# Kernel optimization log

Hardware: AMD Instinct MI355X
Metric: run time of the kernel (lower is better)

Reference implementation:

```python
"""Two-layer hybrid decoder trunk (interleaved + parallel token mixers, adaLN conditioning).

Layer 0 (even): one combined input projection -> [pool channels | q | k | v | SiLU gate];
  mixer A = causal multi-scale pooling (windows 2/4/8/16 over 4 channel groups, pool - identity,
  per-group linear map, per-channel scale), mixer B = strictly causal stick-breaking attention
  (16 heads x 64, no softmax, no positional encoding, swept in 128-query blocks). Branch outputs are
  concatenated, multiplied by SiLU(gate) and sent through one output projection.
Layer 1 (odd): mixer C = short gated convolution y = B * conv3(C * h), times SiLU(gate), output projection.
Every layer: x <- x + (1 + g_c) * Mixer(RMSNorm(x) * (1 + s_c) + m_c), where (m_c, s_c, g_c) come from the
per-sequence conditioning vector c. Final RMSNorm.

Inputs: x (BATCH, SEQ, D_MODEL) float32, c (BATCH, D_MODEL) float32, plus parameters.
Output: (BATCH, SEQ, D_MODEL).
"""
import jax, jax.numpy as jnp
from jax import lax
import numpy as np

D_MODEL = 1024
BATCH = 8
SEQ = 4096
DEPTH = 2

EXPAND = 2
D_INNER = EXPAND * D_MODEL
D_POOL = D_INNER // 2
D_SB = D_INNER - D_POOL
POOL_WINDOWS = (2, 4, 8, 16)
N_POOL_GROUPS = len(POOL_WINDOWS)
POOL_GROUP = D_POOL // N_POOL_GROUPS
SB_HEAD_DIM = 64
SB_HEADS = D_SB // SB_HEAD_DIM
SB_BLOCK = 128
CONV_WIDTH = 3
D_CONV = D_INNER
D_IN_EVEN = D_POOL + 3 * D_SB + D_INNER
D_IN_ODD = 3 * D_CONV + D_INNER
N_EVEN = (DEPTH + 1) // 2
N_ODD = DEPTH // 2
EPS = 1e-6


def rmsnorm(x, g):
    xf = x.astype(jnp.float32)
    y = xf * lax.rsqrt(jnp.mean(xf * xf, axis=-1, keepdims=True) + EPS)
    return (y * g.astype(jnp.float32)).astype(x.dtype)


def adaln_params(c, w, b):
    m = jax.nn.silu(c) @ w + b
    shift, scale, gate = jnp.split(m, 3, axis=-1)
    return shift[:, None, :], scale[:, None, :], gate[:, None, :]


def pool_mixer(u, w_grp, scale):
    bsz, s, _ = u.shape
    uf = u.astype(jnp.float32)
    cs = jnp.cumsum(uf, axis=1)
    pos = jnp.arange(s, dtype=jnp.float32)
    outs = []
    for gi, w in enumerate(POOL_WINDOWS):
        sl = slice(gi * POOL_GROUP, (gi + 1) * POOL_GROUP)
        cg = cs[..., sl]
        prev = jnp.pad(cg, ((0, 0), (w, 0), (0, 0)))[:, :s]
        count = jnp.minimum(pos + 1.0, float(w))[None, :, None]
        outs.append((cg - prev) / count - uf[..., sl])
    p = jnp.stack(outs, axis=2).astype(u.dtype)
    y = jnp.einsum('bsgc,gcd->bsgd', p, w_grp).reshape(bsz, s, D_POOL)
    return y * scale


def stick_breaking_attention(q, k, v):
    bsz, s, _, _ = q.shape
    qh, kh, vh = (jnp.swapaxes(t, 1, 2) for t in (q, k, v))
    inv_sqrt = 1.0 / np.sqrt(SB_HEAD_DIM).astype(np.float32)
    outs = []
    for blk in range(s // SB_BLOCK):
        q0 = blk * SB_BLOCK
        end = q0 + SB_BLOCK
        qb = qh[:, :, q0:end]
        kb = kh[:, :, :end]
        vb = vh[:, :, :end]
        z = jnp.einsum('bhqd,bhkd->bhqk', qb, kb).astype(jnp.float32) * inv_sqrt
        q_pos = jnp.arange(q0, end)[:, None]
        k_pos = jnp.arange(end)[None, :]
        causal = k_pos < q_pos
        log_fail = jnp.where(causal, -jax.nn.softplus(z), 0.0)
        after = lax.cumsum(log_fail, axis=3, reverse=True) - log_fail
        a = jnp.where(causal, jnp.exp(jax.nn.log_sigmoid(z) + after), 0.0)
        outs.append(jnp.einsum('bhqk,bhkd->bhqd', a.astype(vb.dtype), vb))
    o = jnp.concatenate(outs, axis=2)
    return jnp.swapaxes(o, 1, 2).reshape(bsz, s, SB_HEADS * SB_HEAD_DIM)


def even_mixer(h, w_in, pool_w, pool_scale, w_out):
    bsz, s, _ = h.shape
    proj = h @ w_in
    u_pool, q, k, v, gate = jnp.split(
        proj, [D_POOL, D_POOL + D_SB, D_POOL + 2 * D_SB, D_POOL + 3 * D_SB], axis=-1)
    y_pool = pool_mixer(u_pool, pool_w, pool_scale)
    shp = (bsz, s, SB_HEADS, SB_HEAD_DIM)
    y_sb = stick_breaking_attention(q.reshape(shp), k.reshape(shp), v.reshape(shp))
    y = jnp.concatenate([y_pool, y_sb], axis=-1) * jax.nn.silu(gate)
    return y @ w_out


def odd_mixer(h, w_in, conv_w, conv_b, w_out):
    s = h.shape[1]
    proj = h @ w_in
    gb, gc, u, gate = jnp.split(proj, [D_CONV, 2 * D_CONV, 3 * D_CONV], axis=-1)
    u = gc * u
    up = jnp.pad(u, ((0, 0), (CONV_WIDTH - 1, 0), (0, 0)))
    conv = conv_b + sum(up[:, j:j + s] * conv_w[j] for j in range(CONV_WIDTH))
    y = gb * conv * jax.nn.silu(gate)
    return y @ w_out


def setup_inputs(seed: int = 0) -> dict:
    key = jax.random.key(seed)
    ks = jax.random.split(key, 16)
    f32 = jnp.float32
    D = D_MODEL
    nrm = lambda k, shp, sc: jax.random.normal(k, shp, f32) * sc
    return {
        "x": nrm(ks[0], (BATCH, SEQ, D), 1.0),
        "c": nrm(ks[1], (BATCH, D), 1.0),
        "norm_g": 1.0 + nrm(ks[2], (DEPTH, D), 0.02),
        "ada_w": nrm(ks[3], (DEPTH, D, 3 * D), 0.1 * D ** -0.5),
        "ada_b": nrm(ks[4], (DEPTH, 3 * D), 0.01),
        "even_w_in": nrm(ks[5], (N_EVEN, D, D_IN_EVEN), D ** -0.5),
        "pool_w": nrm(ks[6], (N_EVEN, N_POOL_GROUPS, POOL_GROUP, POOL_GROUP), POOL_GROUP ** -0.5),
        "pool_scale": 1.0 + nrm(ks[7], (N_EVEN, D_POOL), 0.02),
        "even_w_out": nrm(ks[8], (N_EVEN, D_INNER, D), D_INNER ** -0.5),
        "odd_w_in": nrm(ks[9], (N_ODD, D, D_IN_ODD), D ** -0.5),
        "conv_w": nrm(ks[10], (N_ODD, CONV_WIDTH, D_CONV), CONV_WIDTH ** -0.5),
        "conv_b": nrm(ks[11], (N_ODD, D_CONV), 0.01),
        "odd_w_out": nrm(ks[12], (N_ODD, D_INNER, D), D_INNER ** -0.5),
        "final_g": 1.0 + nrm(ks[13], (D,), 0.02),
    }


def reference(x, c, norm_g, ada_w, ada_b, even_w_in, pool_w, pool_scale, even_w_out,
              odd_w_in, conv_w, conv_b, odd_w_out, final_g):
    for i in range(DEPTH):
        shift, scale, gate = adaln_params(c, ada_w[i], ada_b[i])
        h = rmsnorm(x, norm_g[i]) * (1.0 + scale) + shift
        j = i // 2
        if i % 2 == 0:
            y = even_mixer(h, even_w_in[j], pool_w[j], pool_scale[j], even_w_out[j])
        else:
            y = odd_mixer(h, odd_w_in[j], conv_w[j], conv_b[j], odd_w_out[j])
        x = x + ((1.0 + gate) * y).astype(x.dtype)
    return rmsnorm(x, final_g)
```

## Files before the change

### kernel.hip

```cpp
#include <hip/hip_runtime.h>
#include <hip/hip_cooperative_groups.h>
#include <cstdio>
#include <cstdint>
namespace pg8 {
#define PG8_LAS __attribute__((address_space(3)))
typedef unsigned short bf16_t;
typedef short bf16x8 __attribute__((ext_vector_type(8)));
typedef float f32x4 __attribute__((ext_vector_type(4)));
typedef unsigned u32x4 __attribute__((ext_vector_type(4)));
constexpr int BM = 256, BK = 64, HALF = 128, HTB = HALF * BK * 2  , STAGE_BYTES = 8 * HTB, NXCD = 8, WGM = 8;

__host__ __device__ __forceinline__ int lds_byte(int r, int c) { const int st = (r >> 4) * 2 + (c >> 5), rr = r & 15, cc = c & 31, ob = rr * 64 + cc * 2; return st * 1024 + (ob ^ (((ob >> 9) & 1) << 5)); }
__host__ __device__ __forceinline__ void stage_rc(int b, int& R, int& C) { const int st = b / 1024, sb = b % 1024, swz = sb ^ (((sb >> 9) & 1) << 5); R = (st >> 1) * 16 + swz / 64; C = (st & 1) * 32 + (swz % 64) / 2; }
__host__ __device__ __forceinline__ int perm32(int rho) { const int n = rho >> 4, i = rho & 15; return 8 * (i >> 2) + 4 * n + (i & 3); }

struct Unit { int pm, pn; };
struct Gemm { const bf16_t* A; const bf16_t* Bt; int M, N, K; };

struct StaticOrder {
    int nM, nN, nwg, G, c;
    __host__ __device__ void init(int M, int N, int G_, int c_) { nM = M / BM; nN = N / BM; nwg = nM * nN; G = G_; c = c_; }
    __host__ __device__ bool next(int i, Unit& u) const {
        const long L = (long)i * G + c; if (L >= nwg) return false;
        int wgid = (int)L; { const int q = nwg / NXCD, r = nwg % NXCD, xcd = wgid % NXCD, off = wgid / NXCD; wgid = (xcd < r ? xcd * (q + 1) : r * (q + 1) + (xcd - r) * q) + off; }
        const int nig = WGM * nN, gid = wgid / nig, fm = gid * WGM, gsz = (nM - fm) < WGM ? (nM - fm) : WGM;
        u.pm = fm + ((wgid % nig) % gsz); u.pn = (wgid % nig) / gsz; return true;
    }
    __device__ __forceinline__ void a_ready(const Unit&) const {}
    __device__ __forceinline__ void done(const Unit&) const {}
};
__device__ __forceinline__ unsigned cvt_pk_bf16(float lo, float hi) { unsigned r; asm volatile("v_cvt_pk_bf16_f32 %0, %1, %2" : "=v"(r) : "v"(lo), "v"(hi)); return r; }
template <class Epi, class Sched, bool ALIGN_EPI = false, bool SP2 = false>
__device__ __forceinline__ void gemm_phase(PG8_LAS unsigned char* lds, const Gemm g, const Sched& S, const Epi& E) {
    const int tid = threadIdx.x, wid = __builtin_amdgcn_readfirstlane(tid >> 6), lane = tid & 63, wr = wid >> 2, wc = wid & 3, fr = lane & 15, fq = lane >> 4;
    const int K = g.K, nt = K / BK;
    unsigned voffA[2], voffB[2];
#pragma unroll
    for (int i = 0; i < 2; ++i) { int R, C; stage_rc(tid * 16 + i * 8192, R, C); const int Rb = Epi::PERM ? ((R & ~31) + perm32(R & 31)) : R;
        voffA[i] = (unsigned)(R * K + C) * 2u; voffB[i] = (unsigned)(Rb * K + C) * 2u; }
    const size_t kstep = (size_t)(BK * 2);
    const size_t hstep = (size_t)HALF * K * 2;
    const size_t tstep = 2 * hstep;
    const unsigned ldsw = (unsigned)wid * 1024u;
    const int aoff = lds_byte(wr * 64 + fr, fq * 8), boff = lds_byte(wc * 32 + fr, fq * 8);
#define PG8_SA(b, h) (((b) * 2 + (h)) * HTB)
#define PG8_SB(b, h) ((4 + (b) * 2 + (h)) * HTB)
#define PG8_STAGE(bufoff, gbase, voff) do { _Pragma("unroll") for (int _i = 0; _i < 2; ++_i) \
        __builtin_amdgcn_global_load_lds((const unsigned*)((const char*)(gbase) + (voff)[_i]), (PG8_LAS unsigned*)(lds + (bufoff) + ldsw + _i * 8192), 16, 0, 0); } while (0)
#define PG8_LDA(dst, b, h) do { _Pragma("unroll") for (int m = 0; m < 4; ++m) _Pragma("unroll") for (int k = 0; k < 2; ++k) dst[m][k] = *(const PG8_LAS bf16x8*)(lds + PG8_SA(b, h) + aoff + m * 2048 + k * 1024); } while (0)
#define PG8_LDB(dst, b, h) do { _Pragma("unroll") for (int n = 0; n < 2; ++n) _Pragma("unroll") for (int k = 0; k < 2; ++k) dst[n][k] = *(const PG8_LAS bf16x8*)(lds + PG8_SB(b, h) + boff + n * 2048 + k * 1024); } while (0)
#define PG8_MMA(ai, bj, At, Bt) do { __builtin_amdgcn_s_setprio(1); _Pragma("unroll") for (int m = 0; m < 4; ++m) _Pragma("unroll") for (int n = 0; n < 2; ++n) _Pragma("unroll") for (int k = 0; k < 2; ++k) \
        acc[ai][bj][m][n] = __builtin_amdgcn_mfma_f32_16x16x32_bf16(Bt[n][k], At[m][k], acc[ai][bj][m][n], 0, 0, 0); __builtin_amdgcn_s_setprio(0); } while (0)
#define PG8_WAIT_V(n) asm volatile("s_waitcnt vmcnt(" #n ")" ::: "memory")
#define PG8_WAIT_L(n) asm volatile("s_waitcnt lgkmcnt(" #n ")" ::: "memory")
#define PG8_BAR __builtin_amdgcn_s_barrier()
#define PG8_SCHED __builtin_amdgcn_sched_barrier(0)
    Unit cur, nxt; int ui = 0;
    if (!S.next(0, cur)) return;
    f32x4 acc[2][2][4][2];
#pragma unroll
    for (int a = 0; a < 2; ++a)
#pragma unroll
        for (int b = 0; b < 2; ++b)
#pragma unroll
            for (int m = 0; m < 4; ++m)
#pragma unroll
                for (int n = 0; n < 2; ++n) acc[a][b][m][n] = (f32x4){0.f, 0.f, 0.f, 0.f};
    bf16x8 At[4][2], B0[2][2], B1[2][2];
    const char* cA = (const char*)g.A + (size_t)cur.pm * tstep; const char* cB = (const char*)g.Bt + (size_t)cur.pn * tstep;
    S.a_ready(cur);
    if constexpr (SP2) {
        PG8_STAGE(PG8_SB(0, 0), cB, voffB); PG8_STAGE(PG8_SB(0, 1), cB + hstep, voffB); PG8_STAGE(PG8_SA(0, 0), cA, voffA); PG8_STAGE(PG8_SA(0, 1), cA + hstep, voffA);
        if (wr == 1) PG8_BAR;
        PG8_WAIT_V(2); PG8_BAR;
        PG8_STAGE(PG8_SB(1, 0), cB + kstep, voffB); PG8_STAGE(PG8_SA(1, 0), cA + kstep, voffA); PG8_STAGE(PG8_SB(1, 1), cB + hstep + kstep, voffB);
        PG8_WAIT_V(6); PG8_BAR;
    } else {
        PG8_STAGE(PG8_SB(0, 0), cB, voffB); PG8_STAGE(PG8_SA(0, 0), cA, voffA); PG8_STAGE(PG8_SB(0, 1), cB + hstep, voffB); PG8_STAGE(PG8_SA(0, 1), cA + hstep, voffA);
        if (wr == 1) PG8_BAR;
        PG8_WAIT_V(4); PG8_BAR;
        PG8_STAGE(PG8_SB(1, 0), cB + kstep, voffB); PG8_STAGE(PG8_SA(1, 0), cA + kstep, voffA); PG8_STAGE(PG8_SB(1, 1), cB + hstep + kstep, voffB);
        PG8_WAIT_V(6); PG8_BAR;
    }
    for (;;) {
        const bool has_next = S.next(ui + 1, nxt);
        const char* nA = has_next ? (const char*)g.A + (size_t)nxt.pm * tstep : cA; const char* nB = has_next ? (const char*)g.Bt + (size_t)nxt.pn * tstep : cB;
        for (int t = 0; t < nt; t += 2) {
            const bool last = (t == nt - 2);
            const char* a1 = cA + (size_t)(t + 1) * kstep;
            const char* a2 = last ? nA : cA + (size_t)(t + 2) * kstep; const char* b2 = last ? nB : cB + (size_t)(t + 2) * kstep;
            const char* a3 = a2 + kstep; const char* b3 = b2 + kstep;
            if (last && has_next) S.a_ready(nxt);
            if constexpr (SP2) {
            PG8_LDB(B0, 0, 0); PG8_LDB(B1, 0, 1); PG8_SCHED; PG8_LDA(At, 0, 0); PG8_STAGE(PG8_SA(1, 1), a1 + hstep, voffA);
            PG8_WAIT_V(8); PG8_WAIT_L(0); PG8_BAR; PG8_MMA(0, 0, At, B0); PG8_MMA(0, 1, At, B1); PG8_BAR; PG8_SCHED;
            PG8_LDA(At, 0, 1); PG8_STAGE(PG8_SB(0, 0), b2, voffB); PG8_STAGE(PG8_SB(0, 1), b2 + hstep, voffB); PG8_STAGE(PG8_SA(0, 0), a2, voffA);
            PG8_WAIT_V(8); PG8_WAIT_L(0); PG8_BAR; PG8_MMA(1, 0, At, B0); PG8_MMA(1, 1, At, B1); PG8_BAR; PG8_SCHED;
            PG8_LDB(B0, 1, 0); PG8_LDB(B1, 1, 1); PG8_SCHED; PG8_LDA(At, 1, 0); PG8_STAGE(PG8_SA(0, 1), a2 + hstep, voffA);
            PG8_WAIT_V(8); PG8_WAIT_L(0); PG8_BAR; PG8_MMA(0, 0, At, B0); PG8_MMA(0, 1, At, B1); PG8_BAR; PG8_SCHED;
            PG8_LDA(At, 1, 1); PG8_STAGE(PG8_SB(1, 0), b3, voffB); PG8_STAGE(PG8_SB(1, 1), b3 + hstep, voffB); PG8_STAGE(PG8_SA(1, 0), a3, voffA);
            PG8_WAIT_V(8); PG8_WAIT_L(0); PG8_BAR; PG8_MMA(1, 0, At, B0); PG8_MMA(1, 1, At, B1); PG8_BAR; PG8_SCHED;
            } else {
            PG8_LDB(B0, 0, 0); PG8_SCHED; PG8_LDA(At, 0, 0); PG8_STAGE(PG8_SA(1, 1), a1 + hstep, voffA);
            PG8_WAIT_L(8); PG8_BAR; PG8_WAIT_L(0); PG8_MMA(0, 0, At, B0); PG8_BAR; PG8_SCHED;
            PG8_LDB(B1, 0, 1); PG8_STAGE(PG8_SB(0, 0), b2, voffB);
            PG8_BAR; PG8_WAIT_L(0); PG8_MMA(0, 1, At, B1); PG8_BAR;
            PG8_LDA(At, 0, 1); PG8_STAGE(PG8_SA(0, 0), a2, voffA);
            PG8_BAR; PG8_WAIT_L(0); PG8_MMA(1, 0, At, B0); PG8_BAR; PG8_SCHED;
            PG8_STAGE(PG8_SB(0, 1), b2 + hstep, voffB);
            PG8_WAIT_V(6); PG8_BAR; PG8_MMA(1, 1, At, B1); PG8_BAR;
            PG8_LDB(B0, 1, 0); PG8_SCHED; PG8_LDA(At, 1, 0); PG8_STAGE(PG8_SA(0, 1), a2 + hstep, voffA);
            PG8_WAIT_L(8); PG8_BAR; PG8_WAIT_L(0); PG8_MMA(0, 0, At, B0); PG8_BAR; PG8_SCHED;
            PG8_LDB(B1, 1, 1); PG8_STAGE(PG8_SB(1, 0), b3, voffB);
            PG8_BAR; PG8_WAIT_L(0); PG8_MMA(0, 1, At, B1); PG8_BAR;
            PG8_LDA(At, 1, 1); PG8_STAGE(PG8_SA(1, 0), a3, voffA);
            PG8_BAR; PG8_WAIT_L(0); PG8_MMA(1, 0, At, B0); PG8_BAR; PG8_SCHED;
            PG8_STAGE(PG8_SB(1, 1), b3 + hstep, voffB);
            PG8_WAIT_V(6); PG8_BAR; PG8_MMA(1, 1, At, B1); PG8_BAR;
            }
        }
        if constexpr (ALIGN_EPI) { if (wr == 0) PG8_BAR; }
        if constexpr (!Epi::AFTER_DRAIN) { E(acc, cur, wr, wc, fr, fq); S.done(cur); }
        if (!has_next) break;
#pragma unroll
        for (int a = 0; a < 2; ++a)
#pragma unroll
            for (int b = 0; b < 2; ++b)
#pragma unroll
                for (int m = 0; m < 4; ++m)
#pragma unroll
                    for (int n = 0; n < 2; ++n) acc[a][b][m][n] = (f32x4){0.f, 0.f, 0.f, 0.f};
        cur = nxt; cA = nA; cB = nB; ++ui;
        if constexpr (ALIGN_EPI) { if (wr == 1) PG8_BAR; }
    }
    PG8_WAIT_V(0);
    if constexpr (!ALIGN_EPI) { if (wr == 0) PG8_BAR; }
    PG8_BAR;
    if constexpr (Epi::AFTER_DRAIN) { E.fused(acc, cur, wr, wc, fr, fq, lds, wid, lane); S.done(cur); }
#undef PG8_SA
#undef PG8_SB
#undef PG8_STAGE
#undef PG8_LDA
#undef PG8_LDB
#undef PG8_MMA
#undef PG8_WAIT_V
#undef PG8_WAIT_L
#undef PG8_BAR
#undef PG8_SCHED
}
}
#define XB_TMO      128
#define XB_XCNT(j)  (256  + 64 * (j))
#define XB_XSUB(j)  (1280 + 64 * (j))
#define XB_XGEN(j)  (2304 + 64 * (j))
#define XB_TOP      3328
#define XB_TOPGEN   3392
#define XCD_BAR_WORDS 3456
#define XB_SPIN_CAP (1u << 18)
#define LAS __attribute__((address_space(3)))

__device__ __forceinline__ unsigned xb_ld(unsigned* p)              { return __hip_atomic_load(p, __ATOMIC_RELAXED, __HIP_MEMORY_SCOPE_AGENT); }
__device__ __forceinline__ unsigned xb_add(unsigned* p, unsigned v) { return __hip_atomic_fetch_add(p, v, __ATOMIC_RELAXED, __HIP_MEMORY_SCOPE_AGENT); }
__device__ __forceinline__ unsigned xb_xcc_id() { return (unsigned)__builtin_amdgcn_s_getreg((3 << 11) | 20) & 0xFu; }
#define XB_SPIN(cond, bar) do { unsigned _sp = 0; while (cond) { __builtin_amdgcn_s_sleep(1); \
    if ((++_sp & 255u) == 0u) { if (xb_ld(&(bar)[XB_TMO])) break; if (_sp > XB_SPIN_CAP) { atomicAdd(&(bar)[XB_TMO], 1u); break; } } } } while (0)

struct XcdBarrier {
    unsigned* bar; unsigned x;
    volatile LAS unsigned* st;
};

__device__ __forceinline__ XcdBarrier xcd_barrier_post(unsigned* bar, volatile LAS unsigned* st) {
    XcdBarrier b; b.bar = bar; b.x = xb_xcc_id(); b.st = st;
    if (threadIdx.x == 0) (void)xb_add(&bar[XB_XCNT(b.x)], 1u);
    return b;
}
__device__ __forceinline__ void xcd_barrier_complete(unsigned* bar, unsigned x, unsigned& nloc, unsigned& nx) {
    const unsigned G = gridDim.x * gridDim.y * gridDim.z;
    unsigned sum, cnt, mine, sp = 0u;
    for (;;) {
        sum = 0u; cnt = 0u; mine = 0u;
#pragma unroll
        for (unsigned j = 0; j < 16; ++j) { const unsigned c = xb_ld(&bar[XB_XCNT(j)]); sum += c; cnt += (c > 0u) ? 1u : 0u; mine = (j == x) ? c : mine; }
        if (sum == G) break;
        __builtin_amdgcn_s_sleep(1);
        if ((++sp & 255u) == 0u) { if (xb_ld(&bar[XB_TMO])) break; if (sp > XB_SPIN_CAP) { atomicAdd(&bar[XB_TMO], 1u); break; } }
    }
    nloc = mine > 0u ? mine : 1u; nx = cnt > 0u ? cnt : 1u;
}

__device__ __forceinline__ void xcd_barrier(const XcdBarrier& b) {
    asm volatile("s_waitcnt vmcnt(0)" ::: "memory");
    __syncthreads();
    if (threadIdx.x == 0) {
        unsigned* bar = b.bar;
        __builtin_amdgcn_s_waitcnt(0);
        unsigned nloc = b.st[0], nx = b.st[1];
        if (nloc == 0u) { xcd_barrier_complete(bar, b.x, nloc, nx); b.st[0] = nloc; b.st[1] = nx; }
        const unsigned old = xb_add(&bar[XB_XSUB(b.x)], 1u);
        const unsigned gen = old / nloc;
        if (old + 1u == (gen + 1u) * nloc) {
            __builtin_amdgcn_fence(__ATOMIC_RELEASE, "agent");
            asm volatile("s_waitcnt vmcnt(0)" ::: "memory");
            const unsigned og = xb_add(&bar[XB_TOP], 1u);
            const unsigned tg = og / nx;
            if (og + 1u == (tg + 1u) * nx) xb_add(&bar[XB_TOPGEN], 1u);
            else XB_SPIN(xb_ld(&bar[XB_TOPGEN]) == tg, bar);
            __builtin_amdgcn_fence(__ATOMIC_ACQUIRE, "agent");
            xb_add(&bar[XB_XGEN(b.x)], 1u);
            asm volatile("s_waitcnt vmcnt(0)" ::: "memory");
        } else {
            XB_SPIN(xb_ld(&bar[XB_XGEN(b.x)]) == gen, bar);
            __builtin_amdgcn_fence(__ATOMIC_ACQUIRE, "agent");
            asm volatile("s_waitcnt vmcnt(0)" ::: "memory");
        }
    }
    __syncthreads();
}

namespace cg = cooperative_groups;
namespace mk {
using pg8::bf16_t; using pg8::bf16x8; using pg8::f32x4; using pg8::u32x4; using pg8::Unit; using pg8::Gemm;
typedef float f32x16 __attribute__((ext_vector_type(16)));
typedef float f32x2 __attribute__((ext_vector_type(2)));
typedef unsigned u32x2 __attribute__((ext_vector_type(2)));
typedef __bf16 bf16x2_t __attribute__((ext_vector_type(2)));

constexpr int D = 1024, NB = 8, S = 4096, M = NB * S, NT = 512;
constexpr float EPS = 1e-6f, LOG2E = 1.4426950408889634f, QSCALE = 0.125f * 1.4426950408889634f;
constexpr size_t MiB = 1ull << 20;
constexpr size_t WS_MOD = 0;
constexpr size_t WS_BAR = 200704;
constexpr size_t WS_W0A = 256 * 1024;
constexpr size_t WS_WV  = WS_W0A + 10 * MiB;
constexpr size_t WS_WO0 = WS_WV + 2 * MiB;
constexpr size_t WS_WP  = WS_WO0 + 4 * MiB;
constexpr size_t WS_W1  = WS_WP + MiB / 2;
constexpr size_t WS_WO1 = WS_W1 + 16 * MiB;
constexpr size_t WS_H   = WS_WO1 + 4 * MiB;
constexpr size_t WS_BIG = WS_H + 64 * MiB;
constexpr size_t WS_U = WS_BIG, WS_Q = WS_BIG + 64 * MiB, WS_K = WS_BIG + 128 * MiB, WS_VT = WS_BIG + 192 * MiB, WS_G = WS_BIG + 256 * MiB;
constexpr size_t WS_UP = WS_BIG, WS_G1 = WS_BIG + 128 * MiB;
constexpr size_t WS_END = WS_BIG + 384 * MiB;

struct Args { const float* in[14]; float* out; unsigned char* ws; int ph_lo, ph_hi; };

#define MK_DI __device__ __forceinline__
MK_DI unsigned pk(float lo, float hi) { f32x2 v = {lo, hi}; return __builtin_bit_cast(unsigned, __builtin_convertvector(v, bf16x2_t)); }
MK_DI float bflo(unsigned w) { return __uint_as_float(w << 16); }
MK_DI float bfhi(unsigned w) { return __uint_as_float(w & 0xffff0000u); }
MK_DI float silu_f(float v) { return v * __builtin_amdgcn_rcpf(1.0f + __builtin_amdgcn_exp2f(-v * LOG2E)); }
MK_DI void unpack8(const u32x4 w, float (&f)[8]) { f[0] = bflo(w.x); f[1] = bfhi(w.x); f[2] = bflo(w.y); f[3] = bfhi(w.y); f[4] = bflo(w.z); f[5] = bfhi(w.z); f[6] = bflo(w.w); f[7] = bfhi(w.w); }
MK_DI u32x4 pack8(const float (&f)[8]) { u32x4 w; w.x = pk(f[0], f[1]); w.y = pk(f[2], f[3]); w.z = pk(f[4], f[5]); w.w = pk(f[6], f[7]); return w; }

MK_DI void p0_adaln(const float* c, const float* ada_w, const float* ada_b, float* mod, float* sm) {
    const int tid = threadIdx.x;
    for (int blk = blockIdx.x; blk < 192; blk += gridDim.x) {
        for (int i = tid; i < 8192; i += NT) sm[i] = silu_f(c[i]);
        __syncthreads();
        const int col = tid & 31, ks = tid >> 5;
        const int gcn = blk * 32 + col, l = gcn / 3072, n = gcn % 3072;
        float acc[8];
#pragma unroll
        for (int b = 0; b < 8; ++b) acc[b] = 0.f;
        const float* w = ada_w + (size_t)l * 1024 * 3072 + n;
        for (int kk0 = 0; kk0 < 64; kk0 += 16) {
            float wv[16];
#pragma unroll
            for (int u = 0; u < 16; ++u) wv[u] = w[(size_t)(ks + 16 * (kk0 + u)) * 3072];
#pragma unroll
            for (int u = 0; u < 16; ++u) {
                const int k = ks + 16 * (kk0 + u);
#pragma unroll
                for (int b = 0; b < 8; ++b) acc[b] += sm[b * 1024 + k] * wv[u];
            }
        }
        float* red = sm + 8192;
#pragma unroll
        for (int b = 0; b < 8; ++b) red[(ks * 32 + col) * 8 + b] = acc[b];
        __syncthreads();
        if (tid < 256) {
            const int cc = tid & 31, b = tid >> 5; float s = 0.f;
            for (int k2 = 0; k2 < 16; ++k2) s += red[(k2 * 32 + cc) * 8 + b];
            const int g2 = blk * 32 + cc, l2 = g2 / 3072, n2 = g2 % 3072;
            mod[(l2 * 8 + b) * 3072 + n2] = s + ada_b[l2 * 3072 + n2];
        }
        __syncthreads();
    }
}

MK_DI void p0_transpose(const Args& a, float* sm) {
    const int tid = threadIdx.x;
    unsigned char* ws = a.ws;
    for (int t = blockIdx.x; t < 1168; t += gridDim.x) {
        const float* src; bf16_t* dst; int ld, K, tn, tk, mode;
        if (t < 320)       { src = a.in[5];  ld = 6144; K = 1024; tn = t >> 2; tk = t & 3; mode = 0; dst = (bf16_t*)(ws + WS_W0A); }
        else if (t < 384)  { const int u = t - 320; src = a.in[5] + 3072; ld = 6144; K = 1024; tn = u >> 2; tk = u & 3; mode = 1; dst = (bf16_t*)(ws + WS_WV); }
        else if (t < 512)  { const int u = t - 384; src = a.in[8];  ld = 1024; K = 2048; tn = u >> 3; tk = u & 7; mode = 1; dst = (bf16_t*)(ws + WS_WO0); }
        else if (t < 528)  { const int u = t - 512, g = u >> 2; src = a.in[6] + g * 65536; ld = 256; K = 256; tn = u & 3; tk = 0; mode = 1; dst = (bf16_t*)(ws + WS_WP) + g * 65536; }
        else if (t < 1040) { const int u = t - 528; src = a.in[9];  ld = 8192; K = 1024; tn = u >> 2; tk = u & 3; mode = 2; dst = (bf16_t*)(ws + WS_W1); }
        else               { const int u = t - 1040; src = a.in[12]; ld = 1024; K = 2048; tn = u >> 3; tk = u & 7; mode = 1; dst = (bf16_t*)(ws + WS_WO1); }
        const int nn = tid & 63, n1 = tn * 64 + nn, kr = tid >> 6;
        int col;
        if (mode == 0) col = n1 < 3072 ? n1 : n1 + 1024;
        else if (mode == 1) col = n1;
        else { const int pn = n1 >> 8, bj = (n1 >> 7) & 1, wc = (n1 >> 5) & 3, n = (n1 >> 4) & 1, fq = (n1 >> 2) & 3, j = n1 & 3; col = (2 * bj + n) * 2048 + 64 * pn + 16 * wc + 4 * fq + j; }
        const float* sp = src + (size_t)(tk * 256 + kr) * ld + col;
        float v[32];
#pragma unroll
        for (int e = 0; e < 32; ++e) v[e] = sp[(size_t)(8 * e) * ld];
#pragma unroll
        for (int e = 0; e < 32; ++e) sm[nn * 257 + kr + 8 * e] = v[e];
        __syncthreads();
#pragma unroll
        for (int i = 0; i < 4; ++i) {
            const int p = tid + 512 * i, wn = p & 63, kc = (p >> 6) * 8;
            float f[8];
#pragma unroll
            for (int j = 0; j < 8; ++j) f[j] = sm[wn * 257 + kc + j];
            *(u32x4*)(dst + (size_t)(tn * 64 + wn) * K + tk * 256 + kc) = pack8(f);
        }
        __syncthreads();
    }
}

MK_DI float wave_sum(float v) {
#pragma unroll
    for (int off = 32; off >= 1; off >>= 1) v += __shfl_xor(v, off);
    return v;
}
MK_DI void p_norm_mod(const float* xin, const float* g, const float* modl, bf16_t* H) {
    const int tid = threadIdx.x, lane = tid & 63, wid = tid >> 6, stride = gridDim.x * 8;
    for (int rowa = blockIdx.x * 8 + wid; rowa < M; rowa += 2 * stride) {
        const bool ok1 = rowa + stride < M;
        int rows[2]; rows[0] = rowa; rows[1] = ok1 ? rowa + stride : rowa;
        f32x4 v[2][4];
#pragma unroll
        for (int q = 0; q < 2; ++q)
#pragma unroll
            for (int j = 0; j < 4; ++j) v[q][j] = *(const f32x4*)(xin + (size_t)rows[q] * D + 4 * lane + 256 * j);
#pragma unroll
        for (int q = 0; q < 2; ++q) {
            float ss = 0.f;
#pragma unroll
            for (int j = 0; j < 4; ++j) ss += v[q][j].x * v[q][j].x + v[q][j].y * v[q][j].y + v[q][j].z * v[q][j].z + v[q][j].w * v[q][j].w;
            ss = wave_sum(ss);
            const float rstd = rsqrtf(ss * (1.0f / 1024.0f) + EPS);
            const float* mb = modl + (rows[q] >> 12) * 3072 + 4 * lane;
            if (q == 0 || ok1) {
#pragma unroll
                for (int j = 0; j < 4; ++j) {
                    const f32x4 gv = *(const f32x4*)(g + 4 * lane + 256 * j), sh = *(const f32x4*)(mb + 256 * j), sc = *(const f32x4*)(mb + 1024 + 256 * j);
                    const f32x4 hh = (v[q][j] * rstd) * gv * (sc + 1.0f) + sh;
                    u32x2 w; w.x = pk(hh.x, hh.y); w.y = pk(hh.z, hh.w);
                    *(u32x2*)(H + (size_t)rows[q] * D + 4 * lane + 256 * j) = w;
                }
            }
        }
    }
}
MK_DI void p_final_norm(float* xo, const float* g) {
    const int tid = threadIdx.x, lane = tid & 63, wid = tid >> 6, stride = gridDim.x * 8;
    for (int rowa = blockIdx.x * 8 + wid; rowa < M; rowa += 2 * stride) {
        const bool ok1 = rowa + stride < M;
        int rows[2]; rows[0] = rowa; rows[1] = ok1 ? rowa + stride : rowa;
        f32x4 v[2][4];
#pragma unroll
        for (int q = 0; q < 2; ++q)
#pragma unroll
            for (int j = 0; j < 4; ++j) v[q][j] = *(const f32x4*)(xo + (size_t)rows[q] * D + 4 * lane + 256 * j);
#pragma unroll
        for (int q = 0; q < 2; ++q) {
            float ss = 0.f;
#pragma unroll
            for (int j = 0; j < 4; ++j) ss += v[q][j].x * v[q][j].x + v[q][j].y * v[q][j].y + v[q][j].z * v[q][j].z + v[q][j].w * v[q][j].w;
            ss = wave_sum(ss);
            const float rstd = rsqrtf(ss * (1.0f / 1024.0f) + EPS);
            if (q == 0 || ok1) {
#pragma unroll
                for (int j = 0; j < 4; ++j) { const f32x4 gv = *(const f32x4*)(g + 4 * lane + 256 * j); *(f32x4*)(xo + (size_t)rows[q] * D + 4 * lane + 256 * j) = (v[q][j] * rstd) * gv; }
            }
        }
    }
}

struct EpiProj0 {
    static constexpr bool PERM = true, AFTER_DRAIN = false;
    bf16_t *U, *Q, *Kh, *G;
    MK_DI void operator()(const f32x4 (&acc)[2][2][4][2], const Unit& u, int wr, int wc, int fr, int fq) const {
        const int reg = u.pn >> 2, row0 = u.pm * 256 + wr * 64 + fr, cb = u.pn * 256 + wc * 32 + 8 * fq;
#pragma unroll
        for (int ai = 0; ai < 2; ++ai)
#pragma unroll
            for (int m = 0; m < 4; ++m) {
                const int row = row0 + ai * 128 + m * 16;
#pragma unroll
                for (int bj = 0; bj < 2; ++bj) {
                    const int c = cb + bj * 128; f32x4 v0 = acc[ai][bj][m][0], v1 = acc[ai][bj][m][1]; bf16_t* ptr;
                    if (reg == 0) ptr = U + (size_t)row * 1024 + c;
                    else if (reg == 1) { v0 *= QSCALE; v1 *= QSCALE; ptr = Q + (size_t)row * 1024 + (c - 1024); }
                    else if (reg == 2) { const int cc = c - 2048; ptr = Kh + ((size_t)((row >> 12) * 16 + (cc >> 6)) * 4096 + (row & 4095)) * 64 + (cc & 63); }
                    else { v0.x = silu_f(v0.x); v0.y = silu_f(v0.y); v0.z = silu_f(v0.z); v0.w = silu_f(v0.w); v1.x = silu_f(v1.x); v1.y = silu_f(v1.y); v1.z = silu_f(v1.z); v1.w = silu_f(v1.w);
                           ptr = G + (size_t)row * 2048 + (c - 3072); }
                    u32x4 w; w.x = pk(v0.x, v0.y); w.y = pk(v0.z, v0.w); w.z = pk(v1.x, v1.y); w.w = pk(v1.z, v1.w);
                    *(u32x4*)ptr = w;
                }
            }
    }
};
struct EpiVt {
    static constexpr bool PERM = true, AFTER_DRAIN = false;
    bf16_t* Vt;
    MK_DI void operator()(const f32x4 (&acc)[2][2][4][2], const Unit& u, int wr, int wc, int fr, int fq) const {
        const int row0 = u.pm * 256 + wr * 64 + fr, cb = u.pn * 256 + wc * 32 + 8 * fq;
#pragma unroll
        for (int ai = 0; ai < 2; ++ai)
#pragma unroll
            for (int m = 0; m < 4; ++m) {
                const int row = row0 + ai * 128 + m * 16;
#pragma unroll
                for (int bj = 0; bj < 2; ++bj) {
                    const f32x4 v0 = acc[ai][bj][m][0], v1 = acc[ai][bj][m][1];
                    u32x4 w; w.x = pk(v0.x, v0.y); w.y = pk(v0.z, v0.w); w.z = pk(v1.x, v1.y); w.w = pk(v1.z, v1.w);
                    *(u32x4*)(Vt + (size_t)row * 32768 + cb + bj * 128) = w;
                }
            }
    }
};
struct EpiRes {
    static constexpr bool PERM = false, AFTER_DRAIN = false;
    const float* res; float* out; const float* gate;
    MK_DI void operator()(const f32x4 (&acc)[2][2][4][2], const Unit& u, int wr, int wc, int fr, int fq) const {
        const int row0 = u.pm * 256 + wr * 64 + fr, col0 = u.pn * 256 + wc * 32 + 4 * fq, b = (u.pm * 256) >> 12;
        f32x4 gv[2][2];
#pragma unroll
        for (int bj = 0; bj < 2; ++bj)
#pragma unroll
            for (int n = 0; n < 2; ++n) gv[bj][n] = *(const f32x4*)(gate + b * 3072 + col0 + bj * 128 + n * 16) + 1.0f;
#pragma unroll
        for (int ai = 0; ai < 2; ++ai)
#pragma unroll
            for (int m = 0; m < 4; ++m) {
                const size_t off = (size_t)(row0 + ai * 128 + m * 16) * 1024 + col0;
#pragma unroll
                for (int bj = 0; bj < 2; ++bj)
#pragma unroll
                    for (int n = 0; n < 2; ++n) { const size_t o = off + bj * 128 + n * 16; const f32x4 r = *(const f32x4*)(res + o); *(f32x4*)(out + o) = r + gv[bj][n] * acc[ai][bj][m][n]; }
            }
    }
};
struct EpiGate {
    static constexpr bool PERM = false, AFTER_DRAIN = false;
    bf16_t *UP, *G1;
    MK_DI void operator()(const f32x4 (&acc)[2][2][4][2], const Unit& u, int wr, int wc, int fr, int fq) const {
        const int row0 = u.pm * 256 + wr * 64 + fr, ch0 = u.pn * 64 + wc * 16 + 4 * fq;
#pragma unroll
        for (int ai = 0; ai < 2; ++ai)
#pragma unroll
            for (int m = 0; m < 4; ++m) {
                const size_t off = (size_t)(row0 + ai * 128 + m * 16) * 2048 + ch0;
                const f32x4 gb = acc[ai][0][m][0], gc = acc[ai][0][m][1], uu = acc[ai][1][m][0], gt = acc[ai][1][m][1];
                const f32x4 up = gc * uu;
                f32x4 gg; gg.x = gb.x * silu_f(gt.x); gg.y = gb.y * silu_f(gt.y); gg.z = gb.z * silu_f(gt.z); gg.w = gb.w * silu_f(gt.w);
                u32x2 w0, w1; w0.x = pk(up.x, up.y); w0.y = pk(up.z, up.w); w1.x = pk(gg.x, gg.y); w1.y = pk(gg.z, gg.w);
                *(u32x2*)(UP + off) = w0; *(u32x2*)(G1 + off) = w1;
            }
    }
};
struct EpiPool {
    static constexpr bool PERM = true, AFTER_DRAIN = false;
    bf16_t* G; const float* pscale;
    MK_DI void operator()(const f32x4 (&acc)[2][2][4][2], const Unit& u, int wr, int wc, int fr, int fq) const {
        const int row0 = (u.pm & 127) * 256 + wr * 64 + fr, cb = u.pn * 256 + wc * 32 + 8 * fq;
        f32x4 ps[2][2];
#pragma unroll
        for (int bj = 0; bj < 2; ++bj) { ps[bj][0] = *(const f32x4*)(pscale + cb + bj * 128); ps[bj][1] = *(const f32x4*)(pscale + cb + bj * 128 + 4); }
#pragma unroll
        for (int ai = 0; ai < 2; ++ai)
#pragma unroll
            for (int m = 0; m < 4; ++m) {
                const int row = row0 + ai * 128 + m * 16;
#pragma unroll
                for (int bj = 0; bj < 2; ++bj) {
                    bf16_t* ptr = G + (size_t)row * 2048 + cb + bj * 128;
                    const u32x4 gw = *(const u32x4*)ptr;
                    const f32x4 v0 = acc[ai][bj][m][0] * ps[bj][0], v1 = acc[ai][bj][m][1] * ps[bj][1];
                    u32x4 w; w.x = pk(v0.x * bflo(gw.x), v0.y * bfhi(gw.x)); w.y = pk(v0.z * bflo(gw.y), v0.w * bfhi(gw.y));
                    w.z = pk(v1.x * bflo(gw.z), v1.y * bfhi(gw.z)); w.w = pk(v1.z * bflo(gw.w), v1.w * bfhi(gw.w));
                    *(u32x4*)ptr = w;
                }
            }
    }
};
struct PoolSched {
    int G, c;
    __device__ bool next(int i, Unit& u) const { const int L = i * G + c; if (L >= 512) return false; u.pm = L; u.pn = L >> 7; return true; }
    MK_DI void a_ready(const Unit&) const {}
    MK_DI void done(const Unit&) const {}
};

MK_DI void p_pool_prep(const bf16_t* U, bf16_t* P) {
    for (int item = blockIdx.x * NT + threadIdx.x; item < 1024 * 128; item += gridDim.x * NT) {
        const int chunk = item & 127, tb = item >> 7, g = chunk >> 5, w = 2 << g, t0 = tb * 32, pos0 = t0 & 4095;
        const bf16_t* up = U + (size_t)t0 * 1024 + chunk * 8;
        bf16_t* pp = P + ((size_t)g * 32768 + t0) * 256 + (chunk & 31) * 8;
        float s[8];
#pragma unroll
        for (int i = 0; i < 8; ++i) s[i] = 0.f;
        for (int i = 1; i < w; ++i) if (pos0 - i >= 0) { float f[8]; unpack8(*(const u32x4*)(up - (ptrdiff_t)i * 1024), f);
#pragma unroll
            for (int e = 0; e < 8; ++e) s[e] += f[e]; }
        for (int tt = 0; tt < 32; ++tt) {
            float cur[8], p[8]; unpack8(*(const u32x4*)(up + (size_t)tt * 1024), cur);
            const int cnt = (pos0 + tt + 1) < w ? (pos0 + tt + 1) : w; const float inv = 1.0f / (float)cnt;
#pragma unroll
            for (int e = 0; e < 8; ++e) { s[e] += cur[e]; p[e] = s[e] * inv - cur[e]; }
            *(u32x4*)(pp + (size_t)tt * 256) = pack8(p);
            const int old = tt - (w - 1);
            if (pos0 + old >= 0) { float f[8]; unpack8(*(const u32x4*)(up + (ptrdiff_t)old * 1024), f);
#pragma unroll
                for (int e = 0; e < 8; ++e) s[e] -= f[e]; }
        }
    }
}

#define MK_MFMA32(a, b, c) __builtin_amdgcn_mfma_f32_32x32x16_bf16((a), (b), (c), 0, 0, 0)
MK_DI void p_attn(const bf16_t* Q, const bf16_t* Kh, const bf16_t* Vt, bf16_t* G) {
    const int tid = threadIdx.x, lane = tid & 63, wid = tid >> 6, r = lane & 31, h = lane >> 5;
    const int pr = (r & 0x13) | ((r & 4) << 1) | ((r & 8) >> 1);
    for (int unit = blockIdx.x * 8 + wid; unit < 16384; unit += gridDim.x * 8) {
        const int qb = unit & 127, head = (unit >> 7) & 15, b = unit >> 11, q0 = qb * 32;
        const bf16_t* qp = Q + (size_t)(b * 4096 + q0 + r) * 1024 + head * 64 + 8 * h;
        bf16x8 qf[4];
#pragma unroll
        for (int kk = 0; kk < 4; ++kk) qf[kk] = *(const bf16x8*)(qp + 16 * kk);
        const bf16_t* kbase = Kh + ((size_t)(b * 16 + head) * 4096 + pr) * 64 + 8 * h;
        const bf16_t* vbase = Vt + (size_t)(head * 64 + r) * 32768 + b * 4096 + 8 * h;
        f32x16 o0, o1;
#pragma unroll
        for (int i = 0; i < 16; ++i) { o0[i] = 0.f; o1[i] = 0.f; }
        float carry = 1.0f;
        bf16x8 kf[4], vf[4], kf1[4], vf1[4];
#pragma unroll
        for (int kk = 0; kk < 4; ++kk) kf[kk] = *(const bf16x8*)(kbase + (size_t)q0 * 64 + 16 * kk);
#pragma unroll
        for (int i = 0; i < 4; ++i) vf[i] = *(const bf16x8*)(vbase + (size_t)(i >> 1) * 32 * 32768 + q0 + 16 * (i & 1));
        { const int kl1 = q0 >= 32 ? q0 - 32 : 0;
#pragma unroll
          for (int kk = 0; kk < 4; ++kk) kf1[kk] = *(const bf16x8*)(kbase + (size_t)kl1 * 64 + 16 * kk);
#pragma unroll
          for (int i = 0; i < 4; ++i) vf1[i] = *(const bf16x8*)(vbase + (size_t)(i >> 1) * 32 * 32768 + kl1 + 16 * (i & 1)); }
        int k0 = q0;
        for (;;) {
            const int k1 = k0 - 32, k2 = k0 - 64, kl = k2 < 0 ? 0 : k2;
            bf16x8 kn[4], vn[4];
#pragma unroll
            for (int kk = 0; kk < 4; ++kk) kn[kk] = *(const bf16x8*)(kbase + (size_t)kl * 64 + 16 * kk);
#pragma unroll
            for (int i = 0; i < 4; ++i) vn[i] = *(const bf16x8*)(vbase + (size_t)(i >> 1) * 32 * 32768 + kl + 16 * (i & 1));
            f32x16 z;
#pragma unroll
            for (int i = 0; i < 16; ++i) z[i] = 0.f;
#pragma unroll
            for (int kk = 0; kk < 4; ++kk) z = MK_MFMA32(kf[kk], qf[kk], z);
            const bool diag = (k0 == q0);
            float ez[16], cf[16];
#pragma unroll
            for (int i = 0; i < 16; ++i) {
                const int krel = 16 * (i >> 3) + 8 * h + (i & 7);
                float zz = fminf(z[i], 100.0f);
                if (diag && krel >= r) zz = -__builtin_inff();
                ez[i] = __builtin_amdgcn_exp2f(zz);
                cf[i] = __builtin_amdgcn_rcpf(1.0f + ez[i]);
            }
#pragma unroll
            for (int i = 6; i >= 0; --i) { cf[i] *= cf[i + 1]; cf[i + 8] *= cf[i + 9]; }
            const float plo = cf[0], phi = cf[8];
            const float plo_p = __shfl_xor(plo, 32), phi_p = __shfl_xor(phi, 32);
            const float pre_hi = carry * (h == 0 ? phi_p : 1.0f);
            const float pre_lo = carry * (phi * phi_p) * (h == 0 ? plo_p : 1.0f);
            carry = carry * (plo * plo_p) * (phi * phi_p);
            float a[16];
#pragma unroll
            for (int i = 0; i < 8; ++i) { a[i] = (ez[i] * cf[i]) * pre_lo; a[i + 8] = (ez[i + 8] * cf[i + 8]) * pre_hi; }
            u32x4 w0, w1;
            w0.x = pk(a[0], a[1]); w0.y = pk(a[2], a[3]); w0.z = pk(a[4], a[5]); w0.w = pk(a[6], a[7]);
            w1.x = pk(a[8], a[9]); w1.y = pk(a[10], a[11]); w1.z = pk(a[12], a[13]); w1.w = pk(a[14], a[15]);
            const bf16x8 p0 = __builtin_bit_cast(bf16x8, w0), p1 = __builtin_bit_cast(bf16x8, w1);
            o0 = MK_MFMA32(vf[0], p0, o0); o0 = MK_MFMA32(vf[1], p1, o0);
            o1 = MK_MFMA32(vf[2], p0, o1); o1 = MK_MFMA32(vf[3], p1, o1);
            if (k1 < 0) break;
            if (__all(carry < 1e-37f)) break;
#pragma unroll
            for (int i = 0; i < 4; ++i) { kf[i] = kf1[i]; vf[i] = vf1[i]; kf1[i] = kn[i]; vf1[i] = vn[i]; }
            k0 = k1;
        }
        bf16_t* gp = G + (size_t)(b * 4096 + q0 + r) * 2048 + 1024 + head * 64 + 4 * h;
#pragma unroll
        for (int g4 = 0; g4 < 4; ++g4) {
            { u32x2* p = (u32x2*)(gp + 8 * g4); const u32x2 gw = *p; u32x2 w;
              w.x = pk(o0[4 * g4] * bflo(gw.x), o0[4 * g4 + 1] * bfhi(gw.x)); w.y = pk(o0[4 * g4 + 2] * bflo(gw.y), o0[4 * g4 + 3] * bfhi(gw.y)); *p = w; }
            { u32x2* p = (u32x2*)(gp + 32 + 8 * g4); const u32x2 gw = *p; u32x2 w;
              w.x = pk(o1[4 * g4] * bflo(gw.x), o1[4 * g4 + 1] * bfhi(gw.x)); w.y = pk(o1[4 * g4 + 2] * bflo(gw.y), o1[4 * g4 + 3] * bfhi(gw.y)); *p = w; }
        }
    }
}

MK_DI void p_conv(const bf16_t* UP, bf16_t* G1, const float* cw, const float* cbias) {
    for (int item = blockIdx.x * NT + threadIdx.x; item < 2048 * 256; item += gridDim.x * NT) {
        const int chunk = item & 255, tb = item >> 8, t0 = tb * 16, pos0 = t0 & 4095, c0 = chunk * 8;
        float w0[8], w1[8], w2[8], bb[8], um2[8], um1[8];
#pragma unroll
        for (int e = 0; e < 8; ++e) { w0[e] = cw[c0 + e]; w1[e] = cw[2048 + c0 + e]; w2[e] = cw[4096 + c0 + e]; bb[e] = cbias[c0 + e]; um2[e] = 0.f; um1[e] = 0.f; }
        const bf16_t* up = UP + (size_t)t0 * 2048 + c0; bf16_t* gp = G1 + (size_t)t0 * 2048 + c0;
        if (pos0 != 0) { unpack8(*(const u32x4*)(up - 4096), um2); unpack8(*(const u32x4*)(up - 2048), um1); }
        for (int tt = 0; tt < 16; ++tt) {
            float cur[8], gg[8], y[8];
            unpack8(*(const u32x4*)(up + (size_t)tt * 2048), cur); unpack8(*(const u32x4*)(gp + (size_t)tt * 2048), gg);
#pragma unroll
            for (int e = 0; e < 8; ++e) { y[e] = gg[e] * (bb[e] + w0[e] * um2[e] + w1[e] * um1[e] + w2[e] * cur[e]); um2[e] = um1[e]; um1[e] = cur[e]; }
            *(u32x4*)(gp + (size_t)tt * 2048) = pack8(y);
        }
    }
}

template <class Epi> MK_DI void run_gemm(PG8_LAS unsigned char* lds, const bf16_t* A, const bf16_t* Bt, int Mr, int Nc, int K, const Epi& E) {
    Gemm g; g.A = A; g.Bt = Bt; g.M = Mr; g.N = Nc; g.K = K;
    pg8::StaticOrder so; so.init(Mr, Nc, (int)gridDim.x, (int)blockIdx.x);
    pg8::gemm_phase<Epi, pg8::StaticOrder, true, true>(lds, g, so, E);
}

__global__ void __launch_bounds__(512, 2) mk_fwd(Args a) {
    extern __shared__ __attribute__((aligned(16))) unsigned char smem[];
    cg::grid_group grid = cg::this_grid();
    PG8_LAS unsigned char* lds = (PG8_LAS unsigned char*)smem;
    float* smf = (float*)smem;
    unsigned char* ws = a.ws;
    const int lo = a.ph_lo, hi = a.ph_hi;
    float* mod = (float*)(ws + WS_MOD);
    bf16_t* H = (bf16_t*)(ws + WS_H);
    bf16_t *U = (bf16_t*)(ws + WS_U), *Q = (bf16_t*)(ws + WS_Q), *Kh = (bf16_t*)(ws + WS_K), *Vt = (bf16_t*)(ws + WS_VT), *G = (bf16_t*)(ws + WS_G);
    bf16_t *UP = (bf16_t*)(ws + WS_UP), *G1 = (bf16_t*)(ws + WS_G1);
#define MK_IN(k) (lo <= (k) && (k) < hi)
    volatile LAS unsigned* xst = (volatile LAS unsigned*)(lds + 131072);
    if (threadIdx.x < 4) xst[threadIdx.x] = 0u;
    __syncthreads();
    XcdBarrier xbar = xcd_barrier_post((unsigned*)(ws + WS_BAR), xst);
    if (lo < 0) grid.sync();
#define MK_SEAM(k) do { if (MK_IN(k) && MK_IN((k) + 1)) xcd_barrier(xbar); } while (0)
    if (MK_IN(0)) { p0_adaln(a.in[1], a.in[3], a.in[4], mod, smf); p0_transpose(a, smf); }
    MK_SEAM(0);
    if (MK_IN(1)) p_norm_mod(a.in[0], a.in[2], mod, H);
    MK_SEAM(1);
    if (MK_IN(2)) {
        EpiProj0 e0; e0.U = U; e0.Q = Q; e0.Kh = Kh; e0.G = G;
        run_gemm(lds, H, (const bf16_t*)(ws + WS_W0A), M, 5120, 1024, e0);
        EpiVt e1; e1.Vt = Vt;
        run_gemm(lds, (const bf16_t*)(ws + WS_WV), H, 1024, M, 1024, e1);
    }
    MK_SEAM(2);
    if (MK_IN(3)) { p_attn(Q, Kh, Vt, G); p_pool_prep(U, H); }
    MK_SEAM(3);
    if (MK_IN(4)) {
        EpiPool e; e.G = G; e.pscale = a.in[7];
        Gemm g; g.A = H; g.Bt = (const bf16_t*)(ws + WS_WP); g.M = 4 * M; g.N = 1024; g.K = 256;
        PoolSched ps; ps.G = (int)gridDim.x; ps.c = (int)blockIdx.x;
        pg8::gemm_phase<EpiPool, PoolSched, true, true>(lds, g, ps, e);
    }
    MK_SEAM(4);
    if (MK_IN(5)) { EpiRes e; e.res = a.in[0]; e.out = a.out; e.gate = mod + 2048; run_gemm(lds, G, (const bf16_t*)(ws + WS_WO0), M, 1024, 2048, e); }
    MK_SEAM(5);
    if (MK_IN(6)) p_norm_mod(a.out, a.in[2] + 1024, mod + 8 * 3072, H);
    MK_SEAM(6);
    if (MK_IN(7)) { EpiGate e; e.UP = UP; e.G1 = G1; run_gemm(lds, H, (const bf16_t*)(ws + WS_W1), M, 8192, 1024, e); }
    MK_SEAM(7);
    if (MK_IN(8)) p_conv(UP, G1, a.in[10], a.in[11]);
    MK_SEAM(8);
    if (MK_IN(9)) { EpiRes e; e.res = a.out; e.out = a.out; e.gate = mod + 8 * 3072 + 2048; run_gemm(lds, G1, (const bf16_t*)(ws + WS_WO1), M, 1024, 2048, e); }
    MK_SEAM(9);
    if (MK_IN(10)) p_final_norm(a.out, a.in[13]);
}
}

#ifndef MK_ONE_LAUNCH
#define MK_ONE_LAUNCH 1
#endif
constexpr int MK_LDS_BYTES = 131072 + 16;
extern "C" void kernel_launch(void* const* d_in, const int* in_sizes, int n_in, void* d_out, int out_size, void* d_ws, size_t ws_size, hipStream_t stream) {
    static int grid = 0;
    if (grid == 0) {
        if (n_in != 14 || out_size != mk::M * mk::D || ws_size < mk::WS_END) { fprintf(stderr, "kernel_launch: unexpected shapes (n_in %d, out %d, ws %zu < %zu)\n", n_in, out_size, ws_size, (size_t)mk::WS_END); grid = -1; return; }
        int dev = 0, cus = 0, per_cu = 0;
        if (hipGetDevice(&dev) != hipSuccess || hipDeviceGetAttribute(&cus, hipDeviceAttributeMultiprocessorCount, dev) != hipSuccess) { grid = -1; return; }
        if (hipFuncSetAttribute((const void*)mk::mk_fwd, hipFuncAttributeMaxDynamicSharedMemorySize, MK_LDS_BYTES) != hipSuccess) { fprintf(stderr, "kernel_launch: hipFuncSetAttribute failed\n"); grid = -1; return; }
        if (hipOccupancyMaxActiveBlocksPerMultiprocessor(&per_cu, (const void*)mk::mk_fwd, 512, MK_LDS_BYTES) != hipSuccess || per_cu < 1) { per_cu = 1; (void)hipGetLastError(); }
        grid = cus;
    }
    if (grid < 0) return;
    if (hipMemsetAsync((char*)d_ws + mk::WS_BAR, 0, XCD_BAR_WORDS * sizeof(unsigned), stream) != hipSuccess) { fprintf(stderr, "kernel_launch: memset of barrier words failed\n"); return; }
    mk::Args a{};
    for (int i = 0; i < 14; ++i) a.in[i] = (const float*)d_in[i];
    a.out = (float*)d_out; a.ws = (unsigned char*)d_ws;
#if MK_ONE_LAUNCH
    a.ph_lo = 0; a.ph_hi = 11;
    void* args[] = {&a};
    hipError_t e = hipLaunchCooperativeKernel((const void*)mk::mk_fwd, dim3(grid), dim3(512), args, MK_LDS_BYTES, stream);
    if (e != hipSuccess) fprintf(stderr, "kernel_launch: cooperative launch failed: %s (grid %d)\n", hipGetErrorString(e), grid);
#else
    for (int ph = 0; ph < 11; ++ph) { a.ph_lo = ph; a.ph_hi = ph + 1; hipLaunchKernelGGL(mk::mk_fwd, dim3(grid), dim3(512), MK_LDS_BYTES, stream, a); }
#endif
}
```

Before: 1.674 ms.

## Fuse causal conv3 into gated input-projection GEMM epilogue with boundary fixup pass

Computes the width-3 causal convolution and gating inside the odd-layer input-projection GEMM epilogue. Rows within each 64-row wave group get their previous two rows through cross-lane shuffles. Values at the group edges are saved to fp32 scratch, and a small fixup phase recomputes the first two rows of each group. This avoids writing the full UP/G1 intermediates and re-reading them in a separate conv pass, at the cost of more epilogue shuffles, extra scratch traffic and another pass over boundary rows.

After: 1.549 ms. 1.08x faster.

```diff
diff --git a/kernel.hip b/kernel.hip
--- a/kernel.hip
+++ b/kernel.hip
@@ -467,6 +467,37 @@
             }
     }
 };
+struct EpiGateConv {
+    static constexpr bool PERM = false, AFTER_DRAIN = false;
+    bf16_t* Y1; float* US; float* GS; const float* cw; const float* cbias;
+    MK_DI void operator()(const f32x4 (&acc)[2][2][4][2], const Unit& u, int wr, int wc, int fr, int fq) const {
+        const int lane = fq * 16 + fr, row0 = u.pm * 256 + wr * 64 + fr, ch0 = u.pn * 64 + wc * 16 + 4 * fq;
+        const f32x4 w0 = *(const f32x4*)(cw + ch0), w1 = *(const f32x4*)(cw + 2048 + ch0), w2 = *(const f32x4*)(cw + 4096 + ch0), cb = *(const f32x4*)(cbias + ch0);
+        const int src1 = (lane & 48) | ((fr + 15) & 15), src2 = (lane & 48) | ((fr + 14) & 15);
+#pragma unroll
+        for (int ai = 0; ai < 2; ++ai) {
+            const int grp = u.pm * 4 + ai * 2 + wr;
+            f32x4 p1 = {0.f, 0.f, 0.f, 0.f}, p2 = {0.f, 0.f, 0.f, 0.f};
+#pragma unroll
+            for (int m = 0; m < 4; ++m) {
+                const f32x4 gb = acc[ai][0][m][0], gc = acc[ai][0][m][1], uu = acc[ai][1][m][0], gt = acc[ai][1][m][1];
+                const f32x4 up = gc * uu;
+                f32x4 gg; gg.x = gb.x * silu_f(gt.x); gg.y = gb.y * silu_f(gt.y); gg.z = gb.z * silu_f(gt.z); gg.w = gb.w * silu_f(gt.w);
+                f32x4 r1, r2;
+                r1.x = __shfl(up.x, src1); r1.y = __shfl(up.y, src1); r1.z = __shfl(up.z, src1); r1.w = __shfl(up.w, src1);
+                r2.x = __shfl(up.x, src2); r2.y = __shfl(up.y, src2); r2.z = __shfl(up.z, src2); r2.w = __shfl(up.w, src2);
+                f32x4 um1 = r1, um2 = r2;
+                if (m > 0) { if (fr == 0) um1 = p1; if (fr < 2) um2 = p2; }
+                p1 = r1; p2 = r2;
+                const f32x4 y = gg * (cb + w0 * um2 + w1 * um1 + w2 * up);
+                u32x2 w; w.x = pk(y.x, y.y); w.y = pk(y.z, y.w);
+                *(u32x2*)(Y1 + (size_t)(row0 + ai * 128 + m * 16) * 2048 + ch0) = w;
+                if (m == 0 && fr < 2) { *(f32x4*)(US + (size_t)(grp * 4 + fr) * 2048 + ch0) = up; *(f32x4*)(GS + (size_t)(grp * 2 + fr) * 2048 + ch0) = gg; }
+                if (m == 3 && fr >= 14) *(f32x4*)(US + (size_t)(grp * 4 + fr - 12) * 2048 + ch0) = up;
+            }
+        }
+    }
+};
 struct EpiPool {
     static constexpr bool PERM = true, AFTER_DRAIN = false;
     bf16_t* G; const float* pscale;
@@ -621,6 +652,22 @@
             for (int e = 0; e < 8; ++e) { y[e] = gg[e] * (bb[e] + w0[e] * um2[e] + w1[e] * um1[e] + w2[e] * cur[e]); um2[e] = um1[e]; um1[e] = cur[e]; }
             *(u32x4*)(gp + (size_t)tt * 2048) = pack8(y);
         }
+    }
+}
+
+MK_DI void p_fixup(const float* US, const float* GS, const float* cw, const float* cbias, bf16_t* Y1) {
+    for (int item = blockIdx.x * NT + threadIdx.x; item < 512 * 2 * 512; item += gridDim.x * NT) {
+        const int c4 = (item & 511) * 4, i = (item >> 9) & 1, grp = item >> 10;
+        const bool first = (grp & 63) == 0;
+        const f32x4 zero = {0.f, 0.f, 0.f, 0.f};
+        const f32x4 cur = *(const f32x4*)(US + (size_t)(grp * 4 + i) * 2048 + c4), gg = *(const f32x4*)(GS + (size_t)(grp * 2 + i) * 2048 + c4);
+        f32x4 um1, um2;
+        if (i == 0) { um1 = first ? zero : *(const f32x4*)(US + (size_t)((grp - 1) * 4 + 3) * 2048 + c4); um2 = first ? zero : *(const f32x4*)(US + (size_t)((grp - 1) * 4 + 2) * 2048 + c4); }
+        else        { um1 = *(const f32x4*)(US + (size_t)(grp * 4) * 2048 + c4);                          um2 = first ? zero : *(const f32x4*)(US + (size_t)((grp - 1) * 4 + 3) * 2048 + c4); }
+        const f32x4 w0 = *(const f32x4*)(cw + c4), w1 = *(const f32x4*)(cw + 2048 + c4), w2 = *(const f32x4*)(cw + 4096 + c4), cb = *(const f32x4*)(cbias + c4);
+        const f32x4 y = gg * (cb + w0 * um2 + w1 * um1 + w2 * cur);
+        u32x2 w; w.x = pk(y.x, y.y); w.y = pk(y.z, y.w);
+        *(u32x2*)(Y1 + (size_t)(grp * 64 + i) * 2048 + c4) = w;
     }
 }
 
@@ -672,9 +719,10 @@
     MK_SEAM(5);
     if (MK_IN(6)) p_norm_mod(a.out, a.in[2] + 1024, mod + 8 * 3072, H);
     MK_SEAM(6);
-    if (MK_IN(7)) { EpiGate e; e.UP = UP; e.G1 = G1; run_gemm(lds, H, (const bf16_t*)(ws + WS_W1), M, 8192, 1024, e); }
+    float* US = (float*)(ws + WS_UP); float* GS = (float*)(ws + WS_UP + 16 * MiB);
+    if (MK_IN(7)) { EpiGateConv e; e.Y1 = G1; e.US = US; e.GS = GS; e.cw = a.in[10]; e.cbias = a.in[11]; run_gemm(lds, H, (const bf16_t*)(ws + WS_W1), M, 8192, 1024, e); }
     MK_SEAM(7);
-    if (MK_IN(8)) p_conv(UP, G1, a.in[10], a.in[11]);
+    if (MK_IN(8)) p_fixup(US, GS, a.in[10], a.in[11], G1);
     MK_SEAM(8);
     if (MK_IN(9)) { EpiRes e; e.res = a.out; e.out = a.out; e.gate = mod + 8 * 3072 + 2048; run_gemm(lds, G1, (const bf16_t*)(ws + WS_WO1), M, 1024, 2048, e); }
     MK_SEAM(9);
```
